# Optimization experiments

Measured on AMD Instinct MI355X. Metric: run time of the kernel, lower is better.

## Reference

```python
import jax, jax.numpy as jnp
from jax import lax

D_MODEL = 1024
BATCH = 2
SEQ = 8192
DEPTH = 4
DEC_BATCH = 32
DEC_SEQ = 1
PAST_LEN = 8192
PAGE_SIZE = 128

N_A_LAYERS = DEPTH // 2
N_B_LAYERS = DEPTH - N_A_LAYERS
POOL_WINDOWS = (2, 4, 8, 16)
N_POOL_GROUPS = len(POOL_WINDOWS)
POOL_GROUP = D_MODEL // N_POOL_GROUPS
POOL_BUF = max(POOL_WINDOWS) - 1
HEAD_DIM = 64
N_HEADS = D_MODEL // HEAD_DIM
N_KV_HEADS = 4
GQ = N_HEADS // N_KV_HEADS
ROT_DIM = HEAD_DIM // 4
ROPE_THETA = 500000.0
SEL_BLOCK = 64
N_SEL = 16
WINDOW = 512
CMP_HIDDEN = 128
N_KV_SLOTS = 4
Q_BLOCK = 64
FORCE_SCORE = 1.0e4
D_FF = -(-(8 * D_MODEL) // (3 * 256)) * 256
EPS = 1e-6


def rmsnorm(x, g):
    xf = x.astype(jnp.float32)
    y = xf * lax.rsqrt(jnp.mean(xf * xf, axis=-1, keepdims=True) + EPS)
    return (y * g.astype(jnp.float32)).astype(x.dtype)


def rope_partial(x, pos):
    half = ROT_DIM // 2
    inv = jnp.power(jnp.float32(ROPE_THETA), -jnp.arange(half, dtype=jnp.float32) * 2.0 / ROT_DIM)
    ang = pos.astype(jnp.float32)[:, None] * inv[None, :]
    cos = jnp.cos(ang)[:, None, :].astype(x.dtype)
    sin = jnp.sin(ang)[:, None, :].astype(x.dtype)
    x1 = x[..., :half]
    x2 = x[..., half:ROT_DIM]
    return jnp.concatenate([x1 * cos - x2 * sin, x2 * cos + x1 * sin, x[..., ROT_DIM:]], axis=-1)


def adaln(x, c, w, b, g):
    mod = (c @ w + b)[:, None, :]
    shift, scale, gate = jnp.split(mod, 3, axis=-1)
    return rmsnorm(x, g) * (1 + scale) + shift, gate


def swiglu(h, w_gu, w_down):
    g, u = jnp.split(h @ w_gu, 2, axis=-1)
    return (jax.nn.silu(g) * u) @ w_down


def masked_softmax(s, mask):
    s = jnp.where(mask, s.astype(jnp.float32), -1e30)
    m = jnp.max(s, axis=-1, keepdims=True)
    p = jnp.where(mask, jnp.exp(s - m), 0.0)
    return p / jnp.maximum(jnp.sum(p, axis=-1, keepdims=True), 1e-30)


def pool_mix(h, prefix, pos0, w_grp, scale):
    B, T, D = h.shape
    full = jnp.concatenate([prefix, h], axis=1).astype(jnp.float32)
    cs = jnp.concatenate([jnp.zeros((B, 1, D), jnp.float32), jnp.cumsum(full, axis=1)], axis=1)
    pos = pos0 + jnp.arange(T)
    hi = cs[:, POOL_BUF + 1:POOL_BUF + 1 + T]
    means = []
    for g, w in enumerate(POOL_WINDOWS):
        ch = slice(g * POOL_GROUP, (g + 1) * POOL_GROUP)
        lo = cs[:, POOL_BUF + 1 - w:POOL_BUF + 1 - w + T, ch]
        cnt = jnp.minimum(w, pos + 1).astype(jnp.float32)[None, :, None]
        means.append((hi[:, :, ch] - lo) / cnt)
    pooled = (jnp.concatenate(means, axis=-1) - h.astype(jnp.float32)).reshape(B, T, N_POOL_GROUPS, POOL_GROUP)
    y = jnp.einsum('btgc,gcd->btgd', pooled, w_grp.astype(jnp.float32)).reshape(B, T, D)
    return (y * scale.astype(jnp.float32)).astype(h.dtype)


def compress_blocks(rows, pe, w1, w2):
    B, nb = rows.shape[:2]
    z = (rows + pe[:, None, :]).transpose(0, 1, 3, 2, 4).reshape(B, nb, N_KV_HEADS, SEL_BLOCK * HEAD_DIM)
    return jax.nn.gelu(z @ w1) @ w2


def shared_kv(x, c, pos, kv_prefix, win_prefix, win_keep, p):
    B, T, _ = x.shape
    mod = (c @ p['ada_kv_w'] + p['ada_kv_b'])[:, None, :]
    shift, scale = jnp.split(mod, 2, axis=-1)
    h = rmsnorm(x, p['norm_kv']) * (1 + scale) + shift
    proj = (h @ p['w_kv']).reshape(B, T, 6, N_KV_HEADS, HEAD_DIM)
    k_sel = rope_partial(rmsnorm(proj[:, :, 2], p['k_norm'][1]), pos)
    k_win = rope_partial(rmsnorm(proj[:, :, 4], p['k_norm'][2]), pos)
    rows_new = jnp.stack([proj[:, :, 0], proj[:, :, 1], k_sel, proj[:, :, 3]], axis=2)
    win_full = jnp.concatenate([win_prefix, jnp.stack([k_win, proj[:, :, 5]], axis=2)], axis=1)
    rows = jnp.concatenate([kv_prefix, rows_new], axis=1)
    L = rows.shape[1]
    nb = -(-L // SEL_BLOCK)
    rows = jnp.pad(rows, ((0, 0), (0, nb * SEL_BLOCK - L), (0, 0), (0, 0), (0, 0)))
    blocks = rows.reshape(B, nb, SEL_BLOCK, N_KV_SLOTS, N_KV_HEADS, HEAD_DIM)
    kc = compress_blocks(blocks[:, :, :, 0], p['cmp_pe'][0], p['cmp_w1'][0], p['cmp_w2'][0])
    kc = rope_partial(rmsnorm(kc, p['k_norm'][0]), (jnp.arange(nb) + 1) * SEL_BLOCK - 1)
    vc = compress_blocks(blocks[:, :, :, 1], p['cmp_pe'][1], p['cmp_w1'][1], p['cmp_w2'][1])
    ksb = blocks[:, :, :, 2].transpose(0, 3, 1, 2, 4)
    vsb = blocks[:, :, :, 3].transpose(0, 3, 1, 2, 4)
    return rows_new, win_full[:, -win_keep:], kc, vc, ksb, vsb, win_full[:, :, 0], win_full[:, :, 1]


def nsa_attention(q, gates, kc, vc, ksb, vsb, kw, vw, q_start):
    B, T = q.shape[:2]
    nb = kc.shape[1]
    n_sel = min(N_SEL, nb)
    qb = Q_BLOCK if T % Q_BLOCK == 0 else T
    sm = HEAD_DIM ** -0.5
    blk = jnp.arange(nb)
    blk_end = (blk + 1) * SEL_BLOCK - 1
    b_idx = jnp.arange(B)[:, None, None, None]
    h_idx = jnp.arange(N_KV_HEADS)[None, :, None, None]

    def one_block(i):
        t0 = i * qb
        qq = lax.dynamic_slice_in_dim(q, t0, qb, axis=1).reshape(B, qb, N_KV_HEADS, GQ, HEAD_DIM)
        gg = lax.dynamic_slice_in_dim(gates, t0, qb, axis=1).reshape(B, qb, N_KV_HEADS, GQ, 3)
        pos = q_start + t0 + jnp.arange(qb)
        s_c = jnp.einsum('bqkgd,bnkd->bkgqn', qq, kc) * sm
        p_c = masked_softmax(s_c, blk_end[None, :] <= pos[:, None])
        o_c = jnp.einsum('bkgqn,bnkd->bqkgd', p_c.astype(vc.dtype), vc)
        cur = pos // SEL_BLOCK
        forced = (blk[None, :] == 0) | (blk[None, :] == cur[:, None]) | (blk[None, :] == cur[:, None] - 1)
        imp = jnp.sum(p_c, axis=2)
        imp = jnp.where(forced, FORCE_SCORE, jnp.where(blk[None, :] > cur[:, None], -1.0, imp))
        _, idx = lax.top_k(imp, n_sel)
        k_g = ksb[b_idx, h_idx, idx]
        v_g = vsb[b_idx, h_idx, idx]
        s_s = jnp.einsum('bqkgd,bkqnsd->bkgqns', qq, k_g) * sm
        key_pos = idx[..., None] * SEL_BLOCK + jnp.arange(SEL_BLOCK)
        mask_s = (key_pos <= pos[:, None, None]).reshape(B, N_KV_HEADS, 1, qb, n_sel * SEL_BLOCK)
        p_s = masked_softmax(s_s.reshape(B, N_KV_HEADS, GQ, qb, n_sel * SEL_BLOCK), mask_s)
        o_s = jnp.einsum('bkgqm,bkqmd->bqkgd', p_s.astype(v_g.dtype),
                         v_g.reshape(B, N_KV_HEADS, qb, n_sel * SEL_BLOCK, HEAD_DIM))
        kk = lax.dynamic_slice_in_dim(kw, t0, WINDOW + qb, axis=1)
        vv = lax.dynamic_slice_in_dim(vw, t0, WINDOW + qb, axis=1)
        wpos = q_start - WINDOW + t0 + jnp.arange(WINDOW + qb)
        dist = pos[:, None] - wpos[None, :]
        mask_w = (wpos[None, :] >= 0) & (dist >= 0) & (dist < WINDOW)
        s_w = jnp.einsum('bqkgd,bmkd->bkgqm', qq, kk) * sm
        p_w = masked_softmax(s_w, mask_w)
        o_w = jnp.einsum('bkgqm,bmkd->bqkgd', p_w.astype(vv.dtype), vv)
        o = gg[..., 0:1] * o_c + gg[..., 1:2] * o_s + gg[..., 2:3] * o_w
        return o.astype(q.dtype).reshape(B, qb, N_HEADS * HEAD_DIM)

    out = lax.map(one_block, jnp.arange(T // qb))
    return out.transpose(1, 0, 2, 3).reshape(B, T, N_HEADS * HEAD_DIM)


def forward_group(x, c, q_start, pool_prefix, kv_prefix, win_prefix, win_keep, p):
    B, T, _ = x.shape
    pos = q_start + jnp.arange(T)
    hq = N_HEADS * HEAD_DIM
    new_pool = []
    for l in range(DEPTH):
        if l < N_A_LAYERS:
            h, gate = adaln(x, c, p['ada_w'][l, 0], p['ada_b'][l, 0], p['norm_mix'][l])
            x = x + gate * pool_mix(h, pool_prefix[l], q_start, p['pool_w'][l], p['pool_scale'][l])
            new_pool.append(jnp.concatenate([pool_prefix[l], h], axis=1)[:, -POOL_BUF:])
        else:
            if l == N_A_LAYERS:
                rows_new, win_state, kc, vc, ksb, vsb, kw, vw = shared_kv(x, c, pos, kv_prefix, win_prefix, win_keep, p)
            j = l - N_A_LAYERS
            h, gate = adaln(x, c, p['ada_w'][l, 0], p['ada_b'][l, 0], p['norm_mix'][l])
            qg = h @ p['w_qg'][j]
            q = rope_partial(rmsnorm(qg[..., :hq].reshape(B, T, N_HEADS, HEAD_DIM), p['q_norm'][j]), pos)
            gates = jax.nn.sigmoid(qg[..., hq:]).reshape(B, T, N_HEADS, 3)
            o = nsa_attention(q, gates, kc, vc, ksb, vsb, kw, vw, q_start)
            x = x + gate * (o @ p['w_o'][j])
        h, gate = adaln(x, c, p['ada_w'][l, 1], p['ada_b'][l, 1], p['norm_ffn'][l])
        x = x + gate * swiglu(h, p['w_gate_up'][l], p['w_down'][l])
    return x, rows_new, win_state, jnp.stack(new_pool)


def setup_inputs(seed: int = 0) -> dict:
    key = jax.random.key(seed)
    ks = jax.random.split(key, 32)
    f32 = jnp.float32
    D = D_MODEL
    n_pages = PAST_LEN // PAGE_SIZE
    n_used = DEC_BATCH * n_pages
    n_phys = n_used + max(1, n_used // 4)
    w_buf = min(WINDOW, PAST_LEN)
    hq = N_HEADS * HEAD_DIM

    def nrm(k, shape, s=1.0):
        return jax.random.normal(k, shape, f32) * s

    def gain(k, shape):
        return 1.0 + 0.05 * jax.random.normal(k, shape, f32)

    page_table = jax.random.permutation(ks[5], n_phys)[:n_used].reshape(DEC_BATCH, n_pages).astype(jnp.int32)
    return {
        'x_prompt': nrm(ks[0], (BATCH, SEQ, D)),
        'x_sample': nrm(ks[1], (DEC_BATCH, DEC_SEQ, D)),
        'cache_kv': nrm(ks[2], (n_phys, PAGE_SIZE, N_KV_SLOTS, N_KV_HEADS, HEAD_DIM)),
        'state_kv_win': nrm(ks[3], (DEC_BATCH, w_buf, 2, N_KV_HEADS, HEAD_DIM)),
        'state_pool': nrm(ks[4], (N_A_LAYERS, DEC_BATCH, POOL_BUF, D)),
        'page_table': page_table,
        'c_prompt': nrm(ks[6], (BATCH, D)),
        'c_sample': nrm(ks[7], (DEC_BATCH, D)),
        'ada_w': nrm(ks[8], (DEPTH, 2, D, 3 * D), 0.3 * D ** -0.5),
        'ada_b': nrm(ks[9], (DEPTH, 2, 3 * D), 0.02),
        'norm_mix': gain(ks[10], (DEPTH, D)),
        'norm_ffn': gain(ks[11], (DEPTH, D)),
        'pool_w': nrm(ks[12], (N_A_LAYERS, N_POOL_GROUPS, POOL_GROUP, POOL_GROUP), POOL_GROUP ** -0.5),
        'pool_scale': gain(ks[13], (N_A_LAYERS, D)),
        'ada_kv_w': nrm(ks[14], (D, 2 * D), 0.3 * D ** -0.5),
        'ada_kv_b': nrm(ks[15], (2 * D,), 0.02),
        'norm_kv': gain(ks[16], (D,)),
        'w_kv': nrm(ks[17], (D, 6 * N_KV_HEADS * HEAD_DIM), D ** -0.5),
        'k_norm': gain(ks[18], (3, HEAD_DIM)),
        'cmp_pe': nrm(ks[19], (2, SEL_BLOCK, HEAD_DIM), 0.1),
# ... rest of the reference not shown
```

## Files before the change

### kernel.hip

```cpp
#include <hip/hip_runtime.h>
#include <cstdio>
#include <cstdint>
#include <hip/hip_bf16.h>
#include <cmath>

#ifndef MK_PER_PHASE
#define MK_PER_PHASE 0
#endif

constexpr int D = 1024, SEQ = 8192, NBP = 2, NBS = 32, MP = NBP * SEQ  , MR = MP + NBS  , MPAD = 16640  ;
constexpr int DFF = 2816, NGU = 2 * DFF, NKV = 1536, NQG = 1072, NQGP = 1280, NADA = 8 * 3072 + 2048  ;
constexpr int NBLK = 128, NBATCH = NBP + NBS  , NBLKT = NBATCH * NBLK  ;
constexpr float EPS = 1e-6f;
constexpr float C2 = 0.125f * 1.4426950408889634f;

constexpr size_t O_Y = 0, O_KV = (size_t)MR * 1024, O_WINP = O_KV + (size_t)MR * 1024, O_WINS = O_WINP + (size_t)2 * 512 * 512, O_POOLP = O_WINS + (size_t)32 * 512 * 512,
                 O_POOLS = O_POOLP + (size_t)2 * 2 * 15 * 1024, O_END = O_POOLS + (size_t)2 * 32 * 15 * 1024;
static_assert(O_END == 43577344, "output size");

constexpr size_t MiB = 1u << 20;
constexpr size_t WS_CTL = 0, CTL_ZERO_BYTES = 1 * MiB;
constexpr size_t WS_MODS = 1 * MiB, WS_CB = 8 * MiB, WS_ROPE = 9 * MiB, WS_BIASPE = 10 * MiB;
constexpr size_t WS_ADAT = 16 * MiB, WS_WGU = 68 * MiB, WS_WDN = 112 * MiB, WS_WKV = 134 * MiB, WS_WQG = 137 * MiB, WS_WO = 142 * MiB, WS_POOLW = 146 * MiB, WS_W1T = 147 * MiB;
constexpr size_t WS_XN = 160 * MiB, WS_XN2 = 193 * MiB, WS_H0 = 226 * MiB, WS_H = 291 * MiB, WS_RAWKV = 381 * MiB, WS_RAWQ = 479 * MiB, WS_KVB = 561 * MiB, WS_WINB = 594 * MiB,
                 WS_QB = 611 * MiB, WS_OB = 644 * MiB, WS_GATES = 677 * MiB, WS_KC = 681 * MiB, WS_VC = 686 * MiB, WS_SELM = 691 * MiB, WS_END = 700 * MiB;
constexpr int CW_BAR = 4096;

#define GAS __attribute__((address_space(1)))
#define LAS __attribute__((address_space(3)))
typedef unsigned short bf16;
typedef float f32x4 __attribute__((ext_vector_type(4)));
typedef float f32x2 __attribute__((ext_vector_type(2)));
typedef unsigned v4u __attribute__((ext_vector_type(4)));
typedef unsigned v2u __attribute__((ext_vector_type(2)));
typedef short bf16x8 __attribute__((ext_vector_type(8)));
#define RLX_AGENT __ATOMIC_RELAXED, __HIP_MEMORY_SCOPE_AGENT
#define LDS_WAIT() asm volatile("s_waitcnt lgkmcnt(0)" ::: "memory")
#define VM_WAIT() asm volatile("s_waitcnt vmcnt(0)" ::: "memory")

__device__ __forceinline__ unsigned f2bf(float f) { unsigned u = __builtin_bit_cast(unsigned, f); return (u + 0x7fffu + ((u >> 16) & 1u)) >> 16; }
__device__ __forceinline__ unsigned pk2(float lo, float hi) { return f2bf(lo) | (f2bf(hi) << 16); }
__device__ __forceinline__ float bf2f(unsigned short u) { return __builtin_bit_cast(float, (unsigned)u << 16); }
__device__ __forceinline__ float wave_sum(float v) {
#pragma unroll
    for (int o = 1; o < 64; o <<= 1) v += __shfl_xor(v, o);
    return v;
}
__device__ __forceinline__ float wave_max(float v) {
#pragma unroll
    for (int o = 1; o < 64; o <<= 1) v = fmaxf(v, __shfl_xor(v, o));
    return v;
}
__device__ __forceinline__ int bidx_of(int row) { return row < MP ? (row >> 13) : ((row - MP + 2) < NBATCH ? (row - MP + 2) : NBATCH - 1); }

namespace pg8 {
#define PG8_LAS __attribute__((address_space(3)))
typedef unsigned short bf16_t;
typedef short bf16x8 __attribute__((ext_vector_type(8)));
typedef float f32x4 __attribute__((ext_vector_type(4)));
typedef unsigned u32x4 __attribute__((ext_vector_type(4)));
constexpr int BM = 256, BK = 64, HALF = 128, HTB = HALF * BK * 2, STAGE_BYTES = 8 * HTB, NXCD = 8, WGM = 8;
__host__ __device__ __forceinline__ int lds_byte(int r, int c) { const int st = (r >> 4) * 2 + (c >> 5), rr = r & 15, cc = c & 31, ob = rr * 64 + cc * 2; return st * 1024 + (ob ^ (((ob >> 9) & 1) << 5)); }
__host__ __device__ __forceinline__ void stage_rc(int b, int& R, int& C) { const int st = b / 1024, sb = b % 1024, swz = sb ^ (((sb >> 9) & 1) << 5); R = (st >> 1) * 16 + swz / 64; C = (st & 1) * 32 + (swz % 64) / 2; }
__host__ __device__ __forceinline__ int perm32(int rho) { const int n = rho >> 4, i = rho & 15; return 8 * (i >> 2) + 4 * n + (i & 3); }
struct Unit { int pm, pn; };
struct Gemm { const bf16_t* A; const bf16_t* Bt; int lda, ldb, K, a_pn_off; };
struct StaticOrder {
    int nM, nN, nwg, G, c;
    __host__ __device__ void init(int M, int N, int G_, int c_) { nM = M / BM; nN = N / BM; nwg = nM * nN; G = G_; c = c_; }
    __host__ __device__ bool next(int i, Unit& u) const {
        const long L = (long)i * G + c; if (L >= nwg) return false;
        int wgid = (int)L; { const int q = nwg / NXCD, r = nwg % NXCD, xcd = wgid % NXCD, off = wgid / NXCD; wgid = (xcd < r ? xcd * (q + 1) : r * (q + 1) + (xcd - r) * q) + off; }
        const int nig = WGM * nN, gid = wgid / nig, fm = gid * WGM, gsz = (nM - fm) < WGM ? (nM - fm) : WGM;
        u.pm = fm + ((wgid % nig) % gsz); u.pn = (wgid % nig) / gsz; return true;
    }
};
template <class Epi>
__device__ __forceinline__ void gemm_phase(PG8_LAS unsigned char* lds, const Gemm g, const StaticOrder& S, const Epi& E) {
// ... 440 lines not shown
    ss += __shfl_xor(ss, 1); ss += __shfl_xor(ss, 2); ss += __shfl_xor(ss, 4); ss += __shfl_xor(ss, 8);
    v = v * rsqrtf(ss * (1.f / 64.f) + EPS) * *(const f32x4*)(gain + 4 * q);
    f32x4 o; o.x = __shfl_xor(v.x, 2); o.y = __shfl_xor(v.y, 2); o.z = __shfl_xor(v.z, 2); o.w = __shfl_xor(v.w, 2);
    if (q < 4) { const f32x4 c0 = *(const f32x4*)(ropep + 8 * (q & 1)), c1 = *(const f32x4*)(ropep + 8 * (q & 1) + 4); const f32x4 cv = {c0.x, c0.z, c1.x, c1.z}, sv = {c0.y, c0.w, c1.y, c1.w};
        v = (q < 2) ? v * cv - o * sv : v * cv + o * sv; }
    return v;
}
__device__ __forceinline__ unsigned long long pk4(f32x4 v) { return (unsigned long long)pk2(v.x, v.y) | ((unsigned long long)pk2(v.z, v.w) << 32); }
__device__ __forceinline__ void skinny_res(Ctx& F, const bf16* As, int lda, int a_grp_off, const bf16* Bt, int ldb, int K, const float* in_hi, float* out_hi, const float* mods, int gate_off, const float* cscale) {
    if (F.vcu >= 64) return;
    const int lane = F.lane, w = F.wave, n = lane & 15, kq = lane >> 4, c0 = 16 * F.vcu;
    const bf16* ap = As + (size_t)n * lda + (c0 >> 8) * a_grp_off + 8 * kq; const bf16* bp = Bt + (size_t)(c0 + n) * ldb + 8 * kq;
    const int kper = K >> 3; f32x4 acc0 = {0.f, 0.f, 0.f, 0.f}, acc1 = {0.f, 0.f, 0.f, 0.f};
    for (int k = w * kper; k < (w + 1) * kper; k += 32) {
        const bf16x8 a0 = *(const bf16x8*)(ap + k), a1 = *(const bf16x8*)(ap + (size_t)16 * lda + k), bb = *(const bf16x8*)(bp + k);
        acc0 = __builtin_amdgcn_mfma_f32_16x16x32_bf16(a0, bb, acc0, 0, 0, 0); acc1 = __builtin_amdgcn_mfma_f32_16x16x32_bf16(a1, bb, acc1, 0, 0, 0); }
    LAS f32x4* red = (LAS f32x4*)F.lds;
    red[(w * 2 + 0) * 64 + lane] = acc0; red[(w * 2 + 1) * 64 + lane] = acc1;
    __syncthreads();
    if (w < 2) { f32x4 a = red[w * 64 + lane];
#pragma unroll
        for (int ww = 1; ww < 8; ++ww) a += red[(ww * 2 + w) * 64 + lane];
        const int col = c0 + n; const float cs = cscale ? cscale[col] : 1.f;
#pragma unroll
        for (int i = 0; i < 4; ++i) { const int srow = 16 * w + 4 * kq + i; const float gt = mods[(size_t)(2 + srow) * NADA + gate_off + col] * cs;
            out_hi[(size_t)srow * D + col] = in_hi[(size_t)srow * D + col] + gt * a[i]; } }
    __syncthreads();
}

__device__ __forceinline__ float gelu_tanh(float x) { const float u = 0.7978845608028654f * (x + 0.044715f * x * x * x); return x * __builtin_amdgcn_rcpf(1.f + __builtin_amdgcn_exp2f(-2.f * 1.4426950408889634f * u)); }
__device__ __forceinline__ bf16x8 pack8(const f32x4 a, const f32x4 b) { v4u w; w.x = pk2(a.x, a.y); w.y = pk2(a.z, a.w); w.z = pk2(b.x, b.y); w.w = pk2(b.z, b.w); return __builtin_bit_cast(bf16x8, w); }
__device__ __forceinline__ void compress_phase(Ctx& F) {
    const int lane = F.lane, wid = F.wave, tid = F.tid, n = lane & 15, kq = lane >> 4;
    const int nper = (NBLKT + F.G - 1) / F.G, c0 = F.vcu * nper; int n_cu = NBLKT - c0; n_cu = n_cu < 0 ? 0 : (n_cu > nper ? nper : n_cu);
    if (nper > 32) return;
    const int nbw = (nper + 7) / 8, bw0 = wid * nbw; int nb_w = n_cu - bw0; nb_w = nb_w < 0 ? 0 : (nb_w > nbw ? nbw : nb_w);
    const int bl = n >> 2, kvh = n & 3; const bool vcol = bl < nb_w;
    int gblk = c0 + bw0 + (vcol ? bl : 0); gblk = gblk < NBLKT ? gblk : NBLKT - 1;
    const int bb = gblk >> 7, blk = gblk & 127;
    const float* base = bb < 2 ? F.out + O_KV + ((size_t)(bb * SEQ + blk * 64)) * 1024 : ((const float*)kin(2)) + ((size_t)((const int*)kin(5))[(bb - 2) * 64 + (blk >> 1)] * 128 + (blk & 1) * 64) * 1024;
    const float* lp = base + kvh * 64 + 8 * kq;
    unsigned soff[2];
#pragma unroll
    for (int i = 0; i < 2; ++i) { int R, C; pg8::stage_rc(tid * 16 + i * 8192, R, C); soff[i] = (unsigned)(R * 4096 + C) * 2u; }
    const int foff = pg8::lds_byte(n, kq * 8);
    LAS unsigned char* lds = F.lds;
#define CSTAGE(buf, s) do { _Pragma("unroll") for (int sl = 0; sl < 2; ++sl) _Pragma("unroll") for (int _i = 0; _i < 2; ++_i) \
        __builtin_amdgcn_global_load_lds((const unsigned*)((const char*)(((bf16*)(F.ws + WS_W1T)) + (size_t)sl * 128 * 4096 + (size_t)(s) * 64) + soff[_i]), (LAS unsigned*)(lds + ((buf) * 2 + sl) * 16384 + wid * 1024 + _i * 8192), 16, 0, 0); } while (0)
    f32x4 acc[2][8];
#pragma unroll
    for (int sl = 0; sl < 2; ++sl)
#pragma unroll
        for (int mt = 0; mt < 8; ++mt) acc[sl][mt] = (f32x4){0.f, 0.f, 0.f, 0.f};
    f32x4 raw[2][2][2];
#define CLOAD(s) do { _Pragma("unroll") for (int sl = 0; sl < 2; ++sl) _Pragma("unroll") for (int e = 0; e < 2; ++e) { const float* p_ = lp + (size_t)(s) * 1024 + sl * 256 + 32 * e; raw[sl][e][0] = *(const f32x4*)p_; raw[sl][e][1] = *(const f32x4*)(p_ + 4); } } while (0)
    __syncthreads();
    CSTAGE(0, 0); CLOAD(0);
    VM_WAIT(); __syncthreads();
    for (int s = 0; s < 64; ++s) {
        const int buf = s & 1; bf16x8 bfr[2][2];
#pragma unroll
        for (int sl = 0; sl < 2; ++sl)
#pragma unroll
            for (int e = 0; e < 2; ++e) bfr[sl][e] = pack8(raw[sl][e][0], raw[sl][e][1]);
        if (s + 1 < 64) { CSTAGE(buf ^ 1, s + 1); CLOAD(s + 1); }
#pragma unroll
        for (int sl = 0; sl < 2; ++sl)
#pragma unroll
            for (int e = 0; e < 2; ++e) { bf16x8 af[8];
#pragma unroll
                for (int mt = 0; mt < 8; ++mt) af[mt] = *(const LAS bf16x8*)(lds + (buf * 2 + sl) * 16384 + foff + mt * 2048 + e * 1024);
#pragma unroll
                for (int mt = 0; mt < 8; ++mt) acc[sl][mt] = __builtin_amdgcn_mfma_f32_16x16x32_bf16(af[mt], bfr[sl][e], acc[sl][mt], 0, 0, 0);
                __builtin_amdgcn_sched_barrier(0); }
        VM_WAIT(); __syncthreads();
    }
#undef CSTAGE
#undef CLOAD
#pragma unroll
    for (int sl = 0; sl < 2; ++sl) {
        bf16x8 hb[4];
#pragma unroll
        for (int e2 = 0; e2 < 4; ++e2) { f32x4 a = acc[sl][2 * e2] + *(const f32x4*)(((float*)(F.ws + WS_BIASPE)) + sl * 128 + 32 * e2 + 4 * kq), b = acc[sl][2 * e2 + 1] + *(const f32x4*)(((float*)(F.ws + WS_BIASPE)) + sl * 128 + 32 * e2 + 16 + 4 * kq);
            a = (f32x4){gelu_tanh(a.x), gelu_tanh(a.y), gelu_tanh(a.z), gelu_tanh(a.w)}; b = (f32x4){gelu_tanh(b.x), gelu_tanh(b.y), gelu_tanh(b.z), gelu_tanh(b.w)}; hb[e2] = pack8(a, b); }
        f32x4 o[4];
        const float* w2b = ((const float*)kin(21)) + (size_t)sl * 128 * 64 + n;
#pragma unroll
        for (int mt2 = 0; mt2 < 4; ++mt2) { o[mt2] = (f32x4){0.f, 0.f, 0.f, 0.f};
#pragma unroll
            for (int e2 = 0; e2 < 4; ++e2) { const float* w2 = w2b + 16 * mt2; float wv[8];
#pragma unroll
                for (int jj = 0; jj < 8; ++jj) wv[jj] = w2[(size_t)(32 * e2 + 16 * (jj >> 2) + 4 * kq + (jj & 3)) * 64];
                const bf16x8 a = pack8((f32x4){wv[0], wv[1], wv[2], wv[3]}, (f32x4){wv[4], wv[5], wv[6], wv[7]});
                o[mt2] = __builtin_amdgcn_mfma_f32_16x16x32_bf16(a, hb[e2], o[mt2], 0, 0, 0); __builtin_amdgcn_sched_barrier(0); } }
        if (sl == 0) {
            float ss = 0.f;
#pragma unroll
            for (int mt2 = 0; mt2 < 4; ++mt2) ss += (o[mt2].x * o[mt2].x + o[mt2].y * o[mt2].y) + (o[mt2].z * o[mt2].z + o[mt2].w * o[mt2].w);
            ss += __shfl_xor(ss, 16); ss += __shfl_xor(ss, 32);
            const float rs = rsqrtf(ss * (1.f / 64.f) + EPS);
#pragma unroll
            for (int mt2 = 0; mt2 < 4; ++mt2) o[mt2] = o[mt2] * rs * *(const f32x4*)(((const float*)kin(18)) + 16 * mt2 + 4 * kq);
            const int pos = (blk + 1) * 64 - 1; const float* rp = ((float*)(F.ws + WS_ROPE)) + (size_t)pos * 16 + (4 * (kq & 1)) * 2;
            f32x4 other; other.x = __shfl_xor(o[0].x, 32); other.y = __shfl_xor(o[0].y, 32); other.z = __shfl_xor(o[0].z, 32); other.w = __shfl_xor(o[0].w, 32);
            const f32x4 cs0 = *(const f32x4*)rp, cs1 = *(const f32x4*)(rp + 4); const f32x4 cv = {cs0.x, cs0.z, cs1.x, cs1.z}, sv = {cs0.y, cs0.w, cs1.y, cs1.w};
            o[0] = (kq < 2) ? o[0] * cv - other * sv : o[0] * cv + other * sv;
        }
        if (vcol) { float* dst = (sl == 0 ? ((float*)(F.ws + WS_KC)) : ((float*)(F.ws + WS_VC))) + ((size_t)(bb * NBLK + blk) * 4 + kvh) * 64 + 4 * kq;
#pragma unroll
            for (int mt2 = 0; mt2 < 4; ++mt2) *(f32x4*)(dst + 16 * mt2) = o[mt2]; }
    }
    __syncthreads();
}

struct Soft { float m[4], l[4], o[4]; };
__device__ __forceinline__ void soft_init(Soft& s) {
#pragma unroll
    for (int g = 0; g < 4; ++g) { s.m[g] = -1e30f; s.l[g] = 0.f; s.o[g] = 0.f; } }
template <class KF, class VF>
__device__ __forceinline__ void attn_block64(LAS float* qs, LAS float* ps, bool valid, KF kf, VF vf, Soft& st, float (&sc)[4], int lane) {
#pragma unroll
    for (int g = 0; g < 4; ++g) sc[g] = 0.f;
#pragma unroll
    for (int d8 = 0; d8 < 8; ++d8) { float kv[8]; kf(d8, kv);
#pragma unroll
        for (int g = 0; g < 4; ++g) { const f32x4 q0 = *(const LAS f32x4*)(qs + g * 64 + d8 * 8), q1 = *(const LAS f32x4*)(qs + g * 64 + d8 * 8 + 4);
            sc[g] += (q0.x * kv[0] + q0.y * kv[1]) + (q0.z * kv[2] + q0.w * kv[3]) + (q1.x * kv[4] + q1.y * kv[5]) + (q1.z * kv[6] + q1.w * kv[7]); } }
    f32x4 pv;
#pragma unroll
    for (int g = 0; g < 4; ++g) { const float sg = valid ? sc[g] : -1e30f; const float mn = fmaxf(st.m[g], wave_max(sg));
        const float p = valid ? __builtin_amdgcn_exp2f(sg - mn) : 0.f; const float corr = __builtin_amdgcn_exp2f(st.m[g] - mn);
        st.l[g] = st.l[g] * corr + wave_sum(p); st.o[g] *= corr; st.m[g] = mn; pv[g] = p; }
    *(LAS f32x4*)(ps + lane * 4) = pv;
    LDS_WAIT(); asm volatile("" ::: "memory");
#pragma unroll 16
    for (int key = 0; key < 64; ++key) { const f32x4 pp = *(const LAS f32x4*)(ps + key * 4); const float v = vf(key);
        st.o[0] += pp.x * v; st.o[1] += pp.y * v; st.o[2] += pp.z * v; st.o[3] += pp.w * v; }
    LDS_WAIT(); asm volatile("" ::: "memory");
}
__device__ __forceinline__ void ld8_bf16(const bf16* p, float (&kv)[8]) { const v4u w = *(const v4u*)p;
    kv[0] = __builtin_bit_cast(float, w.x << 16); kv[1] = __builtin_bit_cast(float, w.x & 0xffff0000u); kv[2] = __builtin_bit_cast(float, w.y << 16); kv[3] = __builtin_bit_cast(float, w.y & 0xffff0000u);
    kv[4] = __builtin_bit_cast(float, w.z << 16); kv[5] = __builtin_bit_cast(float, w.z & 0xffff0000u); kv[6] = __builtin_bit_cast(float, w.w << 16); kv[7] = __builtin_bit_cast(float, w.w & 0xffff0000u); }
__device__ __forceinline__ void ld8_f32(const float* p, float (&kv)[8]) { const f32x4 a = *(const f32x4*)p, b = *(const f32x4*)(p + 4); kv[0] = a.x; kv[1] = a.y; kv[2] = a.z; kv[3] = a.w; kv[4] = b.x; kv[5] = b.y; kv[6] = b.z; kv[7] = b.w; }

__device__ __forceinline__ void cmp_and_select(Ctx& F, LAS float* qs, LAS float* ps, int bb, int kvh, int t, float (&oc)[4], unsigned long long& msk0, unsigned long long& msk1) {
    const int lane = F.lane, cur = t >> 6; Soft st; soft_init(st); float sc0[4], sc1[4];
    const float* kcb = ((float*)(F.ws + WS_KC)) + ((size_t)bb * NBLK * 4 + kvh) * 64; const float* vcb = ((float*)(F.ws + WS_VC)) + ((size_t)bb * NBLK * 4 + kvh) * 64;
    const bool v0 = (lane + 1) * 64 - 1 <= t, v1 = (lane + 65) * 64 - 1 <= t;
    attn_block64(qs, ps, v0, [&](int d8, float (&kv)[8]) { ld8_f32(kcb + (size_t)lane * 256 + d8 * 8, kv); }, [&](int key) { return vcb[(size_t)key * 256 + lane]; }, st, sc0, lane);
    attn_block64(qs, ps, v1, [&](int d8, float (&kv)[8]) { ld8_f32(kcb + (size_t)(64 + lane) * 256 + d8 * 8, kv); }, [&](int key) { return vcb[(size_t)(64 + key) * 256 + lane]; }, st, sc1, lane);
    float imp0 = 0.f, imp1 = 0.f;
#pragma unroll
    for (int g = 0; g < 4; ++g) { const float il = st.l[g] > 0.f ? 1.f / st.l[g] : 0.f; oc[g] = st.o[g] * il;
        imp0 += v0 ? __builtin_amdgcn_exp2f(sc0[g] - st.m[g]) * il : 0.f; imp1 += v1 ? __builtin_amdgcn_exp2f(sc1[g] - st.m[g]) * il : 0.f; }
    bool s0, s1;
    if (cur <= 15) { s0 = lane <= cur; s1 = false; }
    else {
        const int b0 = lane, b1 = lane + 64; const bool c0 = b0 >= 1 && b0 <= cur - 2, c1 = b1 >= 1 && b1 <= cur - 2;
        const float x0 = c0 ? imp0 : -1.f, x1 = c1 ? imp1 : -1.f; int r0 = 0, r1 = 0;
        for (int k = 0; k < 64; ++k) { const float y0 = __shfl(x0, k), y1 = __shfl(x1, k);
            r0 += (y0 > x0 || (y0 == x0 && k < b0)) ? 1 : 0; r0 += (y1 > x0 || (y1 == x0 && (k + 64) < b0)) ? 1 : 0;
            r1 += (y0 > x1 || (y0 == x1 && k < b1)) ? 1 : 0; r1 += (y1 > x1 || (y1 == x1 && (k + 64) < b1)) ? 1 : 0; }
        s0 = (b0 == 0) || (b0 == cur) || (b0 == cur - 1) || (c0 && r0 < 13); s1 = (b1 == cur) || (b1 == cur - 1) || (c1 && r1 < 13);
    }
    msk0 = __ballot(s0); msk1 = __ballot(s1);
}
__device__ __forceinline__ void attn_sample_wg(Ctx& F) {
    const int lane = F.lane, w = F.wave;
    LAS float* qs = (LAS float*)F.lds;
    LAS float* ps = (LAS float*)(F.lds + 1024 + w * 1024);
    LAS unsigned* msk = (LAS unsigned*)(F.lds + 16384);
    LAS float* ocs = (LAS float*)(F.lds + 16384 + 64);
    LAS float* part = (LAS float*)(F.lds + 20480);
    const float* cache = (const float*)kin(2); const int* ptab = (const int*)kin(5);
    for (int task = F.vcu; task < NBS * 4; task += F.G) {
        const int s = task >> 2, kvh = task & 3, row = MP + s, t = SEQ;
        if (w == 0) {
#pragma unroll
            for (int g = 0; g < 4; ++g) qs[g * 64 + lane] = bf2f(((const bf16*)(F.ws + WS_QB))[(size_t)row * D + (kvh * 4 + g) * 64 + lane]);
        }
        __syncthreads();
        if (w == 0) { float oc[4]; unsigned long long m0, m1; cmp_and_select(F, qs, ps, 2 + s, kvh, t, oc, m0, m1);
#pragma unroll
            for (int g = 0; g < 4; ++g) ocs[g * 64 + lane] = oc[g];
            if (lane == 0) { msk[0] = (unsigned)m0; msk[1] = (unsigned)(m0 >> 32); msk[2] = (unsigned)m1; msk[3] = (unsigned)(m1 >> 32); } }
        __syncthreads();
        Soft ss, sw; soft_init(ss); soft_init(sw); float scd[4];
        { int cnt = 0;
// ... 233 lines not shown
  #undef VFR
  #undef PIN
  #undef MX3
  #undef GAPA
  #undef GAPB
  #undef EX
  #undef VRD
  #undef KRD
  #undef STEP
  #undef ENDW
  {auto rr=__builtin_amdgcn_permlane32_swap(__float_as_uint(l_reg),__float_as_uint(l_reg),false,false);l_reg=__uint_as_float(rr[0])+__uint_as_float(rr[1]);}
  if(hi==0){ const float gt=GATES[(rowbase+q0+wid*QBLK+r32)*48+h*3+1+MODE]; wsf[32+r32]=gt*__builtin_amdgcn_rcpf(l_reg); } asm volatile("s_waitcnt lgkmcnt(0)":::"memory");
  float rli[16];
  #pragma unroll
  for(int r=0;r<16;++r)rli[r]=wsf[32+crow(r,hi)];
  bf16*Ow=O+(rowbase+q0+wid*QBLK)*DM+h*D;
  { bf16*stg=(bf16*)(shm+LDS_OST)+wid*2048;
    #pragma unroll
    for(int r=0;r<16;++r){const int orow=crow(r,hi);
      #pragma unroll
      for(int d0=0;d0<2;++d0)stg[orow*64+d0*32+r32]=__float2bfloat16(o[d0][r]*rli[r]);}
    asm volatile("s_waitcnt lgkmcnt(0)":::"memory");
    #pragma unroll
    for(int i=0;i<4;++i){const int row=i*8+(lane>>3),ch=lane&7; const u32x4 v=*(const u32x4*)(stg+row*64+ch*8); const u32x4 pv=*(const u32x4*)(Ow+(long)row*DM+ch*8); u32x4 o4;
      #pragma unroll
      for(int e=0;e<4;++e){ const float lo=__uint_as_float(v[e]<<16)+__uint_as_float(pv[e]<<16), hi2=__uint_as_float(v[e]&0xffff0000u)+__uint_as_float(pv[e]&0xffff0000u); o4[e]=cvtpk_s(lo,hi2); }
      ATTN_STORE16(Ow+(long)row*DM+ch*8,o4);} }
  asm volatile("s_waitcnt lgkmcnt(0)\n\ts_barrier":::"memory");
  #undef DMA_K
  #undef DMA_V
  #undef CMASK
  #undef START
  #undef RESC
  #undef ROT
  #undef SELSTEP
}
constexpr int ATTN_LDS_BYTES=LDS_BYTES;
struct AttnUnit { int bh; int qb; };
template<int THRL=8> __device__ __forceinline__ void attn_phase(char*lds,unsigned char*ws_,int vcu,int G){
  for(int i=0;;++i){ const int L=i*G+vcu; if(L>=BATCH*NHEAD*8*4) break; const int v=L%(BATCH*NHEAD*8), rnd=L/(BATCH*NHEAD*8), s=v&7; AttnUnit u; u.bh=v>>3; u.qb=(rnd==0)?s:(rnd==1)?15-s:(rnd==2)?16+s:31-s;
    unsigned char* ws=uni_ptr(ws_);
    const bf16*Q=(const bf16*)(ws+WS_QB); const bf16*KV=(const bf16*)(ws+WS_KVB); const bf16*WN=(const bf16*)(ws+WS_WINB); bf16*O=(bf16*)(ws+WS_OB); const u32x4*SELM=(const u32x4*)(ws+WS_SELM); const float*GATES=(const float*)(ws+WS_GATES);
    attn_unit<THRL,0,1024>(u.bh/NHEAD,u.bh%NHEAD,u.qb,Q,KV+512,KV+768,O,lds,SELM,GATES);
    asm volatile("s_waitcnt vmcnt(0)":::"memory");
    attn_unit<THRL,1,512>(u.bh/NHEAD,u.bh%NHEAD,u.qb,Q,WN,WN+256,O,lds,nullptr,GATES);
    asm volatile("s_waitcnt vmcnt(0)":::"memory"); }
}
#undef SBAR
#undef WAIT_BAR
}

typedef float f32x16 __attribute__((ext_vector_type(16)));
__device__ __forceinline__ int crow16(int r, int hi) { return (r & 3) + 8 * (r >> 2) + 4 * hi; }
__device__ __forceinline__ void cmpsel_phase(Ctx& F) {
    const int w = F.wave;
    for (int u = F.vcu; u < NBP * 4 * NBLK; u += F.G) {
        unsigned char* ws = uni_ptr(F.ws);
        const bf16* QB = (const bf16*)(ws + WS_QB); const float* KC = (const float*)(ws + WS_KC); const float* VC = (const float*)(ws + WS_VC); const float* GATES = (const float*)(ws + WS_GATES);
        bf16* OB = (bf16*)(ws + WS_OB); v4u* SELM = (v4u*)(ws + WS_SELM);
        int lane = F.lane; asm volatile("" : "+v"(lane));
        const int r32 = lane & 31, hi = lane >> 5, g = r32 >> 3, ql = r32 & 7;
        const int i = u & 127, bk = u >> 7, b = bk >> 2, kvh = bk & 3;
        const int t = 64 * i + 8 * w + ql, row = b * SEQ + t, h = kvh * 4 + g;
        bf16x8 qf[4];
#pragma unroll
        for (int s = 0; s < 4; ++s) qf[s] = *(const bf16x8*)(QB + (size_t)row * D + h * 64 + 16 * s + 8 * hi);
        const float gatev = GATES[(size_t)row * 48 + h * 3];
        const int ntile = (i >> 5) + 1;
        f32x16 p[4];
#pragma unroll
        for (int kt = 0; kt < 4; ++kt) { p[kt] = (f32x16){};
            if (kt < ntile) {
#pragma unroll
                for (int s = 0; s < 4; ++s) { const float* kp = KC + ((size_t)((b * NBLK + 32 * kt + r32) * 4 + kvh)) * 64 + 16 * s + 8 * hi;
                    p[kt] = __builtin_amdgcn_mfma_f32_32x32x16_bf16(pack8(*(const f32x4*)kp, *(const f32x4*)(kp + 4)), qf[s], p[kt], 0, 0, 0); } } }
        const bool lastq = (t & 63) == 63;
        float m = -INFINITY;
#pragma unroll
        for (int kt = 0; kt < 4; ++kt)
#pragma unroll
            for (int r = 0; r < 16; ++r) { const int j = 32 * kt + crow16(r, hi); const bool valid = (j < i) || (j == i && lastq); if (!valid) p[kt][r] = -INFINITY; m = fmaxf(m, p[kt][r]); }
        m = fmaxf(m, __shfl_xor(m, 32)); m = fmaxf(m, -64.f);
        float l = 0.f;
#pragma unroll
        for (int kt = 0; kt < 4; ++kt)
#pragma unroll
            for (int r = 0; r < 16; ++r) { const float e = __builtin_amdgcn_exp2f(p[kt][r] - m); p[kt][r] = e; l += e; }
        l += __shfl_xor(l, 32);
        const float il = l > 0.f ? 1.f / l : 0.f;
#pragma unroll
        for (int kt = 0; kt < 4; ++kt) p[kt] = p[kt] * il;
        f32x16 o[2]; o[0] = (f32x16){}; o[1] = (f32x16){};
#pragma unroll
        for (int kt = 0; kt < 4; ++kt) if (kt < ntile) {
#pragma unroll
            for (int s = 0; s < 2; ++s) { v4u pw; pw.x = pg8::cvt_pk_bf16(p[kt][8 * s + 0], p[kt][8 * s + 1]); pw.y = pg8::cvt_pk_bf16(p[kt][8 * s + 2], p[kt][8 * s + 3]); pw.z = pg8::cvt_pk_bf16(p[kt][8 * s + 4], p[kt][8 * s + 5]); pw.w = pg8::cvt_pk_bf16(p[kt][8 * s + 6], p[kt][8 * s + 7]);
                const bf16x8 pa = __builtin_bit_cast(bf16x8, pw);
#pragma unroll
                for (int d0 = 0; d0 < 2; ++d0) { float vv[8];
#pragma unroll
                    for (int jj = 0; jj < 8; ++jj) vv[jj] = VC[((size_t)((b * NBLK + 32 * kt + 16 * s + 8 * (jj >> 2) + 4 * hi + (jj & 3)) * 4 + kvh)) * 64 + 32 * d0 + r32];
                    o[d0] = __builtin_amdgcn_mfma_f32_32x32x16_bf16(pa, pack8((f32x4){vv[0], vv[1], vv[2], vv[3]}, (f32x4){vv[4], vv[5], vv[6], vv[7]}), o[d0], 0, 0, 0); }
                __builtin_amdgcn_sched_barrier(0); } }
#pragma unroll
        for (int r = 0; r < 16; ++r) { const int rw = crow16(r, hi); const float gt = __shfl(gatev, rw); bf16* op = OB + (size_t)(b * SEQ + 64 * i + 8 * w + (rw & 7)) * D + (kvh * 4 + (rw >> 3)) * 64 + r32;
            op[0] = (bf16)f2bf(gt * o[0][r]); op[32] = (bf16)f2bf(gt * o[1][r]); }
#pragma unroll
        for (int kt = 0; kt < 4; ++kt)
#pragma unroll
            for (int r = 0; r < 16; ++r) { float x = p[kt][r]; x += __shfl_xor(x, 8); x += __shfl_xor(x, 16); p[kt][r] = x; }
        unsigned T = 0u;
        if (i >= 16) {
            unsigned xs[16];
#pragma unroll
            for (int kt = 0; kt < 4; ++kt)
#pragma unroll
                for (int k = 0; k < 4; ++k) { float v = p[kt][k]; v = (g == 1) ? p[kt][4 + k] : v; v = (g == 2) ? p[kt][8 + k] : v; v = (g == 3) ? p[kt][12 + k] : v;
                    const int j = 32 * kt + 8 * g + 4 * hi + k; xs[kt * 4 + k] = (j >= 1 && j <= i - 2) ? __float_as_uint(v) : 0u; }
            for (int bit = 30; bit >= 0; --bit) { const unsigned c = T | (1u << bit); int cnt = 0;
#pragma unroll
                for (int q = 0; q < 16; ++q) cnt += (xs[q] >= c) ? 1 : 0;
                cnt += __shfl_xor(cnt, 8); cnt += __shfl_xor(cnt, 16); cnt += __shfl_xor(cnt, 32);
                if (cnt >= 13) T = c; }
        }
        v4u wd;
#pragma unroll
        for (int kt = 0; kt < 4; ++kt) { unsigned wv = 0u;
#pragma unroll
            for (int r = 0; r < 16; ++r) { const int cr = crow16(r, hi), j = 32 * kt + cr; bool sel;
                if (i >= 16) sel = (j == 0) || (j == i) || (j == i - 1) || (j >= 1 && j <= i - 2 && __float_as_uint(p[kt][r]) >= T); else sel = j <= i;
                wv |= sel ? (1u << cr) : 0u; }
            wv |= (unsigned)__shfl_xor((int)wv, 32); wd[kt] = wv; }
        if (g == 0 && hi == 0) SELM[(size_t)(b * 4 + kvh) * SEQ + t] = wd;
    }
}

constexpr int NPHASES = 31;
__global__ void __launch_bounds__(512, 2) mk_fwd(Args args) {
    extern __shared__ __attribute__((aligned(16))) unsigned char lds_raw[];
    Ctx F;
    F.lds = (LAS unsigned char*)lds_raw; F.tid = threadIdx.x; F.lane = F.tid & 63; F.wave = __builtin_amdgcn_readfirstlane(F.tid >> 6);
    F.G = gridDim.x; { const int bx = blockIdx.x; F.vcu = (F.G % 8 == 0) ? (bx % 8) * (F.G / 8) + bx / 8 : bx; }
    F.gw = F.vcu * 8 + F.wave; F.NGW = F.G * 8;
    F.out = args.out; F.ws = args.ws; unsigned char* ws = args.ws;
    volatile LAS unsigned* MISC = (volatile LAS unsigned*)(F.lds + MISC_OFF);
    for (int u = F.tid; u < (LDS_BYTES - RING_BYTES) / 4; u += 512) ((LAS unsigned*)(F.lds + RING_BYTES))[u] = 0u;
    __syncthreads();
    unsigned* ctl = (unsigned*)(ws + WS_CTL);
    XcdBarrier bar; bar.bar = ctl + CW_BAR; bar.x = 0; bar.st = nullptr;
    const int lo = args.ph_lo, hi = args.ph_hi;
    if (hi - lo > 1) bar = xcd_barrier_post(ctl + CW_BAR, MISC + 8);
    int ph = 0;
    const Ctx& F0 = F;
#define PH_BEGIN if (ph >= lo && ph < hi) { Ctx F = fresh(F0); float* X = F.out + O_Y; (void)X;
#define PH_CLOSE } do { if (ph >= lo && ph + 1 < hi) { XcdBarrier b2_ = bar; asm volatile("" : "+s"(b2_.bar), "+s"(b2_.x)); xcd_barrier(b2_); } ++ph; } while (0)
#define XLO (l == 0 ? (const float*)kin(0) : (const float*)X)
#define XHI (l == 0 ? (const float*)kin(1) : (const float*)(X + (size_t)MP * D))
#define WSB(off) ((bf16*)(F.ws + (off)))
#define WSF(off) ((float*)(F.ws + (off)))
    const int bxi = (int)blockIdx.x;
    PH_BEGIN p0_prologue(F); PH_CLOSE;
    PH_BEGIN pg8::Gemm g{WSB(WS_CB), WSB(WS_ADAT), D, D, D, 0}; pg8::StaticOrder S; S.init(256, NADA, F.G, bxi); pg8::EpiF32 E{WSF(WS_MODS), NADA, 64, (const float*)kin(9), (const float*)kin(15), 8 * 3072};
        pg8::gemm_phase(F.lds, g, S, E); PH_CLOSE;
    for (int l = 0; l < 4; ++l) {
        if (l < 2) {
            PH_BEGIN pass_h(F, l, XLO, XHI); PH_CLOSE;
            PH_BEGIN pass_pool(F); PH_CLOSE;
            PH_BEGIN pg8::Gemm g{WSB(WS_XN2), WSB(WS_POOLW) + (size_t)l * 1024 * 256, D, 256, 256, 256}; pg8::StaticOrder S; S.init(MP, D, F.G, bxi);
                pg8::EpiRes E{XLO, XHI, X, WSF(WS_MODS), (l * 2 + 0) * 3072 + 2048, (const float*)kin(13) + l * D}; pg8::gemm_phase(F.lds, g, S, E);
                skinny_res(F, WSB(WS_XN2) + (size_t)MP * D, D, 256, WSB(WS_POOLW) + (size_t)l * 1024 * 256, 256, 256, XHI, X + (size_t)MP * D, WSF(WS_MODS), (l * 2 + 0) * 3072 + 2048, (const float*)kin(13) + l * D); PH_CLOSE;
        } else {
            const int j = l - 2;
            PH_BEGIN if (l == 2) pass_norm(F, X, X + (size_t)MP * D, (const float*)kin(10) + l * D, (l * 2 + 0) * 3072, WSB(WS_XN), (const float*)kin(16), 8 * 3072, WSB(WS_XN2));
                     else pass_norm(F, X, X + (size_t)MP * D, (const float*)kin(10) + l * D, (l * 2 + 0) * 3072, WSB(WS_XN), nullptr, 0, nullptr); PH_CLOSE;
            PH_BEGIN
                if (l == 2) { pg8::Gemm g{WSB(WS_XN2), WSB(WS_WKV), D, D, D, 0}; pg8::StaticOrder S; S.init(MPAD, NKV, F.G, bxi);
// ... 42 lines not shown
```

Baseline: 3.686 ms.

## Triple-buffer compress-MLP loads, store bf16 compressed K/V, speed top-k threshold search

The compressed-block MLP loop moves from double to triple buffering, waiting with a partial vmcnt so two stages of global loads stay in flight behind the MFMA work. The compression phase also writes bf16 copies of the compressed keys and a transposed bf16 copy of the compressed values. The selection phase reads these directly instead of converting fp32 with strided gathers, and its lane mapping is changed so cross-lane reductions use DPP instead of shuffles. The top-k bit-search now starts at the highest set bit and exits early once the count reaches the target exactly. The result is more workspace traffic for the extra bf16 copies, a rebalanced work split for the 256-CU case, and a wider unroll in another attention loop.

```diff
diff --git a/kernel.hip b/kernel.hip
--- a/kernel.hip
+++ b/kernel.hip
@@ -23,7 +23,7 @@
 constexpr size_t WS_MODS = 1 * MiB, WS_CB = 8 * MiB, WS_ROPE = 9 * MiB, WS_BIASPE = 10 * MiB;
 constexpr size_t WS_ADAT = 16 * MiB, WS_WGU = 68 * MiB, WS_WDN = 112 * MiB, WS_WKV = 134 * MiB, WS_WQG = 137 * MiB, WS_WO = 142 * MiB, WS_POOLW = 146 * MiB, WS_W1T = 147 * MiB;
 constexpr size_t WS_XN = 160 * MiB, WS_XN2 = 193 * MiB, WS_H0 = 226 * MiB, WS_H = 291 * MiB, WS_RAWKV = 381 * MiB, WS_RAWQ = 479 * MiB, WS_KVB = 561 * MiB, WS_WINB = 594 * MiB,
-                 WS_QB = 611 * MiB, WS_OB = 644 * MiB, WS_GATES = 677 * MiB, WS_KC = 681 * MiB, WS_VC = 686 * MiB, WS_SELM = 691 * MiB, WS_END = 700 * MiB;
+                 WS_QB = 611 * MiB, WS_OB = 644 * MiB, WS_GATES = 677 * MiB, WS_KC = 681 * MiB, WS_VC = 686 * MiB, WS_SELM = 691 * MiB, WS_KCB = 693 * MiB, WS_VCT = 696 * MiB, WS_END = 700 * MiB;
 constexpr int CW_BAR = 4096;
 
 #define GAS __attribute__((address_space(1)))
@@ -570,29 +570,24 @@
     for (int sl = 0; sl < 2; ++sl)
 #pragma unroll
         for (int mt = 0; mt < 8; ++mt) acc[sl][mt] = (f32x4){0.f, 0.f, 0.f, 0.f};
-    f32x4 raw[2][2][2];
-#define CLOAD(s) do { _Pragma("unroll") for (int sl = 0; sl < 2; ++sl) _Pragma("unroll") for (int e = 0; e < 2; ++e) { const float* p_ = lp + (size_t)(s) * 1024 + sl * 256 + 32 * e; raw[sl][e][0] = *(const f32x4*)p_; raw[sl][e][1] = *(const f32x4*)(p_ + 4); } } while (0)
+    f32x4 raw[3][2][2][2];
+#define CLOAD(s, r) do { _Pragma("unroll") for (int sl = 0; sl < 2; ++sl) _Pragma("unroll") for (int e = 0; e < 2; ++e) { const float* p_ = lp + (size_t)(s) * 1024 + sl * 256 + 32 * e; raw[r][sl][e][0] = *(const f32x4*)p_; raw[r][sl][e][1] = *(const f32x4*)(p_ + 4); } } while (0)
+#define CITER(s, r) do { \
+        if ((s) + 1 < 64) asm volatile("s_waitcnt vmcnt(12)" ::: "memory"); else asm volatile("s_waitcnt vmcnt(0)" ::: "memory"); \
+        __builtin_amdgcn_s_barrier(); asm volatile("" ::: "memory"); \
+        if ((s) + 2 < 64) { CSTAGE(((r) + 2) % 3, (s) + 2); CLOAD((s) + 2, ((r) + 2) % 3); } \
+        bf16x8 bfr[2][2]; \
+        _Pragma("unroll") for (int sl = 0; sl < 2; ++sl) _Pragma("unroll") for (int e = 0; e < 2; ++e) bfr[sl][e] = pack8(raw[r][sl][e][0], raw[r][sl][e][1]); \
+        _Pragma("unroll") for (int sl = 0; sl < 2; ++sl) _Pragma("unroll") for (int e = 0; e < 2; ++e) { bf16x8 af[8]; \
+            _Pragma("unroll") for (int mt = 0; mt < 8; ++mt) af[mt] = *(const LAS bf16x8*)(lds + ((r) * 2 + sl) * 16384 + foff + mt * 2048 + e * 1024); \
+            _Pragma("unroll") for (int mt = 0; mt < 8; ++mt) acc[sl][mt] = __builtin_amdgcn_mfma_f32_16x16x32_bf16(af[mt], bfr[sl][e], acc[sl][mt], 0, 0, 0); \
+            __builtin_amdgcn_sched_barrier(0); } \
+    } while (0)
     __syncthreads();
-    CSTAGE(0, 0); CLOAD(0);
-    VM_WAIT(); __syncthreads();
-    for (int s = 0; s < 64; ++s) {
-        const int buf = s & 1; bf16x8 bfr[2][2];
-#pragma unroll
-        for (int sl = 0; sl < 2; ++sl)
-#pragma unroll
-            for (int e = 0; e < 2; ++e) bfr[sl][e] = pack8(raw[sl][e][0], raw[sl][e][1]);
-        if (s + 1 < 64) { CSTAGE(buf ^ 1, s + 1); CLOAD(s + 1); }
-#pragma unroll
-        for (int sl = 0; sl < 2; ++sl)
-#pragma unroll
-            for (int e = 0; e < 2; ++e) { bf16x8 af[8];
-#pragma unroll
-                for (int mt = 0; mt < 8; ++mt) af[mt] = *(const LAS bf16x8*)(lds + (buf * 2 + sl) * 16384 + foff + mt * 2048 + e * 1024);
-#pragma unroll
-                for (int mt = 0; mt < 8; ++mt) acc[sl][mt] = __builtin_amdgcn_mfma_f32_16x16x32_bf16(af[mt], bfr[sl][e], acc[sl][mt], 0, 0, 0);
-                __builtin_amdgcn_sched_barrier(0); }
-        VM_WAIT(); __syncthreads();
-    }
+    CSTAGE(0, 0); CLOAD(0, 0); CSTAGE(1, 1); CLOAD(1, 1);
+    for (int s0 = 0; s0 < 60; s0 += 12) { CITER(s0, 0); CITER(s0 + 1, 1); CITER(s0 + 2, 2); CITER(s0 + 3, 0); CITER(s0 + 4, 1); CITER(s0 + 5, 2); CITER(s0 + 6, 0); CITER(s0 + 7, 1); CITER(s0 + 8, 2); CITER(s0 + 9, 0); CITER(s0 + 10, 1); CITER(s0 + 11, 2); }
+    CITER(60, 0); CITER(61, 1); CITER(62, 2); CITER(63, 0);
+#undef CITER
 #undef CSTAGE
 #undef CLOAD
 #pragma unroll
@@ -626,7 +621,13 @@
         }
         if (vcol) { float* dst = (sl == 0 ? ((float*)(F.ws + WS_KC)) : ((float*)(F.ws + WS_VC))) + ((size_t)(bb * NBLK + blk) * 4 + kvh) * 64 + 4 * kq;
 #pragma unroll
-            for (int mt2 = 0; mt2 < 4; ++mt2) *(f32x4*)(dst + 16 * mt2) = o[mt2]; }
+            for (int mt2 = 0; mt2 < 4; ++mt2) *(f32x4*)(dst + 16 * mt2) = o[mt2];
+            if (sl == 0) { bf16* kb = ((bf16*)(F.ws + WS_KCB)) + ((size_t)((bb * 4 + kvh) * NBLK + blk)) * 64 + 4 * kq;
+#pragma unroll
+                for (int mt2 = 0; mt2 < 4; ++mt2) *(unsigned long long*)(kb + 16 * mt2) = pk4(o[mt2]); }
+            else { bf16* vt = ((bf16*)(F.ws + WS_VCT)) + ((size_t)((bb * 4 + kvh) * 64 + 4 * kq)) * NBLK + blk;
+#pragma unroll
+                for (int mt2 = 0; mt2 < 4; ++mt2) { vt[(size_t)(16 * mt2 + 0) * NBLK] = (bf16)f2bf(o[mt2].x); vt[(size_t)(16 * mt2 + 1) * NBLK] = (bf16)f2bf(o[mt2].y); vt[(size_t)(16 * mt2 + 2) * NBLK] = (bf16)f2bf(o[mt2].z); vt[(size_t)(16 * mt2 + 3) * NBLK] = (bf16)f2bf(o[mt2].w); } } }
     }
     __syncthreads();
 }
@@ -651,7 +652,7 @@
         st.l[g] = st.l[g] * corr + wave_sum(p); st.o[g] *= corr; st.m[g] = mn; pv[g] = p; }
     *(LAS f32x4*)(ps + lane * 4) = pv;
     LDS_WAIT(); asm volatile("" ::: "memory");
-#pragma unroll 16
+#pragma unroll 32
     for (int key = 0; key < 64; ++key) { const f32x4 pp = *(const LAS f32x4*)(ps + key * 4); const float v = vf(key);
         st.o[0] += pp.x * v; st.o[1] += pp.y * v; st.o[2] += pp.z * v; st.o[3] += pp.w * v; }
     LDS_WAIT(); asm volatile("" ::: "memory");
@@ -991,14 +992,19 @@
 
 typedef float f32x16 __attribute__((ext_vector_type(16)));
 __device__ __forceinline__ int crow16(int r, int hi) { return (r & 3) + 8 * (r >> 2) + 4 * hi; }
+__device__ __forceinline__ float dpp_xor1(float v) { return __builtin_bit_cast(float, __builtin_amdgcn_update_dpp(0, __builtin_bit_cast(int, v), 0xB1, 0xf, 0xf, true)); }
+__device__ __forceinline__ float dpp_xor2(float v) { return __builtin_bit_cast(float, __builtin_amdgcn_update_dpp(0, __builtin_bit_cast(int, v), 0x4E, 0xf, 0xf, true)); }
+__device__ __forceinline__ int dpp_xor1i(int v) { return __builtin_amdgcn_update_dpp(0, v, 0xB1, 0xf, 0xf, true); }
+__device__ __forceinline__ int dpp_xor2i(int v) { return __builtin_amdgcn_update_dpp(0, v, 0x4E, 0xf, 0xf, true); }
 __device__ __forceinline__ void cmpsel_phase(Ctx& F) {
     const int w = F.wave;
-    for (int u = F.vcu; u < NBP * 4 * NBLK; u += F.G) {
+    const bool bal = (F.G == 256); const int nmine = bal ? (F.vcu < 128 ? 2 : 6) : (NBP * 4 * NBLK - F.vcu + F.G - 1) / F.G, ubase = bal ? (F.vcu < 128 ? 768 + 2 * F.vcu : 6 * (F.vcu - 128)) : F.vcu, ustep = bal ? 1 : F.G;
+    for (int ui = 0; ui < nmine; ++ui) { const int u = ubase + ui * ustep;
         unsigned char* ws = uni_ptr(F.ws);
-        const bf16* QB = (const bf16*)(ws + WS_QB); const float* KC = (const float*)(ws + WS_KC); const float* VC = (const float*)(ws + WS_VC); const float* GATES = (const float*)(ws + WS_GATES);
+        const bf16* QB = (const bf16*)(ws + WS_QB); const bf16* KCB = (const bf16*)(ws + WS_KCB); const bf16* VCT = (const bf16*)(ws + WS_VCT); const float* GATES = (const float*)(ws + WS_GATES);
         bf16* OB = (bf16*)(ws + WS_OB); v4u* SELM = (v4u*)(ws + WS_SELM);
         int lane = F.lane; asm volatile("" : "+v"(lane));
-        const int r32 = lane & 31, hi = lane >> 5, g = r32 >> 3, ql = r32 & 7;
+        const int r32 = lane & 31, hi = lane >> 5, g = r32 & 3, ql = r32 >> 2;
         const int i = u & 127, bk = u >> 7, b = bk >> 2, kvh = bk & 3;
         const int t = 64 * i + 8 * w + ql, row = b * SEQ + t, h = kvh * 4 + g;
         bf16x8 qf[4];
@@ -1011,8 +1017,8 @@
         for (int kt = 0; kt < 4; ++kt) { p[kt] = (f32x16){};
             if (kt < ntile) {
 #pragma unroll
-                for (int s = 0; s < 4; ++s) { const float* kp = KC + ((size_t)((b * NBLK + 32 * kt + r32) * 4 + kvh)) * 64 + 16 * s + 8 * hi;
-                    p[kt] = __builtin_amdgcn_mfma_f32_32x32x16_bf16(pack8(*(const f32x4*)kp, *(const f32x4*)(kp + 4)), qf[s], p[kt], 0, 0, 0); } } }
+                for (int s = 0; s < 4; ++s) { const bf16x8 ka = *(const bf16x8*)(KCB + ((size_t)((b * 4 + kvh) * NBLK + 32 * kt + r32)) * 64 + 16 * s + 8 * hi);
+                    p[kt] = __builtin_amdgcn_mfma_f32_32x32x16_bf16(ka, qf[s], p[kt], 0, 0, 0); } } }
         const bool lastq = (t & 63) == 63;
         float m = -INFINITY;
 #pragma unroll
@@ -1036,18 +1042,16 @@
             for (int s = 0; s < 2; ++s) { v4u pw; pw.x = pg8::cvt_pk_bf16(p[kt][8 * s + 0], p[kt][8 * s + 1]); pw.y = pg8::cvt_pk_bf16(p[kt][8 * s + 2], p[kt][8 * s + 3]); pw.z = pg8::cvt_pk_bf16(p[kt][8 * s + 4], p[kt][8 * s + 5]); pw.w = pg8::cvt_pk_bf16(p[kt][8 * s + 6], p[kt][8 * s + 7]);
                 const bf16x8 pa = __builtin_bit_cast(bf16x8, pw);
 #pragma unroll
-                for (int d0 = 0; d0 < 2; ++d0) { float vv[8];
-#pragma unroll
-                    for (int jj = 0; jj < 8; ++jj) vv[jj] = VC[((size_t)((b * NBLK + 32 * kt + 16 * s + 8 * (jj >> 2) + 4 * hi + (jj & 3)) * 4 + kvh)) * 64 + 32 * d0 + r32];
-                    o[d0] = __builtin_amdgcn_mfma_f32_32x32x16_bf16(pa, pack8((f32x4){vv[0], vv[1], vv[2], vv[3]}, (f32x4){vv[4], vv[5], vv[6], vv[7]}), o[d0], 0, 0, 0); }
-                __builtin_amdgcn_sched_barrier(0); } }
-#pragma unroll
-        for (int r = 0; r < 16; ++r) { const int rw = crow16(r, hi); const float gt = __shfl(gatev, rw); bf16* op = OB + (size_t)(b * SEQ + 64 * i + 8 * w + (rw & 7)) * D + (kvh * 4 + (rw >> 3)) * 64 + r32;
+                for (int d0 = 0; d0 < 2; ++d0) { const bf16* vp = VCT + ((size_t)((b * 4 + kvh) * 64 + 32 * d0 + r32)) * NBLK + 32 * kt + 16 * s + 4 * hi;
+                    const v2u lo = *(const v2u*)vp, hi8 = *(const v2u*)(vp + 8); const v4u vb = {lo.x, lo.y, hi8.x, hi8.y};
+                    o[d0] = __builtin_amdgcn_mfma_f32_32x32x16_bf16(pa, __builtin_bit_cast(bf16x8, vb), o[d0], 0, 0, 0); } } }
+#pragma unroll
+        for (int r = 0; r < 16; ++r) { const int rw = crow16(r, hi); const float gt = __shfl(gatev, rw); bf16* op = OB + (size_t)(b * SEQ + 64 * i + 8 * w + (rw >> 2)) * D + (kvh * 4 + (rw & 3)) * 64 + r32;
             op[0] = (bf16)f2bf(gt * o[0][r]); op[32] = (bf16)f2bf(gt * o[1][r]); }
 #pragma unroll
         for (int kt = 0; kt < 4; ++kt)
 #pragma unroll
-            for (int r = 0; r < 16; ++r) { float x = p[kt][r]; x += __shfl_xor(x, 8); x += __shfl_xor(x, 16); p[kt][r] = x; }
+            for (int r = 0; r < 16; ++r) { float x = p[kt][r]; x += dpp_xor1(x); x += dpp_xor2(x); p[kt][r] = x; }
         unsigned T = 0u;
         if (i >= 16) {
             unsigned xs[16];
@@ -1056,11 +1060,19 @@
 #pragma unroll
                 for (int k = 0; k < 4; ++k) { float v = p[kt][k]; v = (g == 1) ? p[kt][4 + k] : v; v = (g == 2) ? p[kt][8 + k] : v; v = (g == 3) ? p[kt][12 + k] : v;
                     const int j = 32 * kt + 8 * g + 4 * hi + k; xs[kt * 4 + k] = (j >= 1 && j <= i - 2) ? __float_as_uint(v) : 0u; }
-            for (int bit = 30; bit >= 0; --bit) { const unsigned c = T | (1u << bit); int cnt = 0;
+            unsigned mx = 0u;
+#pragma unroll
+            for (int q = 0; q < 16; ++q) mx = xs[q] > mx ? xs[q] : mx;
+            { int t_ = (int)mx; int o1 = dpp_xor1i(t_); t_ = t_ > o1 ? t_ : o1; int o2 = dpp_xor2i(t_); t_ = t_ > o2 ? t_ : o2; int o3 = __shfl_xor(t_, 32); t_ = t_ > o3 ? t_ : o3; mx = (unsigned)t_; }
+            mx = (unsigned)wave_max(__uint_as_float(mx) > 0.f ? (float)(31 - __builtin_clz(mx | 1u)) : 0.f);
+            bool done = false;
+            for (int bit = (int)mx; bit >= 0; --bit) { const unsigned c = T | (1u << bit); int cnt = 0;
 #pragma unroll
                 for (int q = 0; q < 16; ++q) cnt += (xs[q] >= c) ? 1 : 0;
-                cnt += __shfl_xor(cnt, 8); cnt += __shfl_xor(cnt, 16); cnt += __shfl_xor(cnt, 32);
-                if (cnt >= 13) T = c; }
+                cnt += dpp_xor1i(cnt); cnt += dpp_xor2i(cnt); cnt += __shfl_xor(cnt, 32);
+                if (!done && cnt >= 13) T = c;
+                done = done || (cnt == 13);
+                if (__all(done)) break; }
         }
         v4u wd;
 #pragma unroll
```

Measured after the change: 3.536 ms. -4.1%, faster.
